# Optimization experiments

Measured on AMD Instinct MI355X. Metric: run time of the kernel, lower is better.

## Reference

```python
"""Hybrid decoder block: one layer of a parallel-branch (Griffin-style gated merge) trunk.

Layer l (pre-RMSNorm everywhere, plain residual adds):
  h  = x + 0.5 * SwiGLU_1(RMSNorm(x))                      # macaron half-step FFN (before mixing)
  u  = RMSNorm(h);  P = u @ W_in                           # ONE combined input projection
       P columns -> [pool | q | k_cmp v_cmp | k_slc v_slc | k_win v_win | nsa gates | merge gates]
  a  = causal multi-scale pooling mixer (windows 2/4/8/16 per channel group)
  b  = native sparse attention (compressed / gathered top-k blocks / sliding window), NoPE
  m  = sigmoid(gp) * (a @ W_pool_up) + sigmoid(gn) * (b @ W_nsa_up)
  h  = h + m @ W_out                                      # ONE output projection
  h  = h + 0.5 * SwiGLU_2(RMSNorm(h))                      # macaron half-step FFN (after mixing)
out = RMSNorm_final(h)
Inputs: x (BATCH, SEQ, D_MODEL) float32 and per-layer weights stacked on a leading DEPTH axis.
Output: (BATCH, SEQ, D_MODEL).
"""
import jax, jax.numpy as jnp
from jax import lax
import numpy as np

D_MODEL = 2048
BATCH = 2
SEQ = 8192
DEPTH = 1

D_FF = 5632
POOL_WINDOWS = (2, 4, 8, 16)
POOL_GROUPS = 4
POOL_GROUP_DIM = 256
POOL_WIDTH = POOL_GROUPS * POOL_GROUP_DIM
N_HEADS = 16
N_KV_GROUPS = 4
HEADS_PER_GROUP = N_HEADS // N_KV_GROUPS
HEAD_DIM = 128
Q_WIDTH = N_HEADS * HEAD_DIM
KV_WIDTH = N_KV_GROUPS * HEAD_DIM
CMP_BLOCK = 32
CMP_STRIDE = 16
CMP_HIDDEN = 256
SEL_BLOCK = 64
SEL_TOPK = 16
WINDOW = 512
NSA_Q_BLOCK = 64
N_NSA_BRANCHES = 3
FORCE_BONUS = 1000.0
IN_WIDTH = POOL_WIDTH + Q_WIDTH + 6 * KV_WIDTH + N_NSA_BRANCHES * N_HEADS + 2 * D_MODEL
RMS_EPS = 1e-6


def rms_norm(x, g):
    xf = x.astype(jnp.float32)
    y = xf * lax.rsqrt(jnp.mean(xf * xf, axis=-1, keepdims=True) + RMS_EPS)
    return (y * g.astype(jnp.float32)).astype(x.dtype)


def swiglu(x, w_gate, w_up, w_down):
    return (jax.nn.silu(x @ w_gate) * (x @ w_up)) @ w_down


def masked_softmax(s, mask):
    s = jnp.where(mask, s.astype(jnp.float32), -jnp.inf)
    m = jnp.max(s, axis=-1, keepdims=True)
    m = jnp.where(jnp.isfinite(m), m, 0.0)
    p = jnp.exp(s - m)
    return p / jnp.maximum(jnp.sum(p, axis=-1, keepdims=True), 1e-30)


def pool_mixer(xp, pool_w, pool_scale):
    B, S, _ = xp.shape
    xf = xp.astype(jnp.float32)
    csum = jnp.concatenate([jnp.zeros((B, 1, POOL_WIDTH), jnp.float32), jnp.cumsum(xf, axis=1)], axis=1)
    t = jnp.arange(S)
    outs = []
    for gi, win in enumerate(POOL_WINDOWS):
        sl = slice(gi * POOL_GROUP_DIM, (gi + 1) * POOL_GROUP_DIM)
        cg = csum[..., sl]
        lo = jnp.maximum(t + 1 - win, 0)
        cnt = jnp.minimum(t + 1, win).astype(jnp.float32)
        outs.append((cg[:, 1:] - cg[:, lo]) / cnt[None, :, None] - xf[..., sl])
    pooled = jnp.stack(outs, axis=2).astype(xp.dtype)
    y = jnp.einsum('bsgc,gcd->bsgd', pooled, pool_w).reshape(B, S, POOL_WIDTH)
    return y * pool_scale


def compress_blocks(t, pe, w1, w2):
    B, S, G, Dh = t.shape
    n_sub = CMP_BLOCK // CMP_STRIDE
    n_chunk = S // CMP_STRIDE
    n_cmp = n_chunk - n_sub + 1
    c = t.reshape(B, n_chunk, CMP_STRIDE, G, Dh)
    blocks = jnp.concatenate([c[:, i:i + n_cmp] for i in range(n_sub)], axis=2)
    blocks = blocks + pe[None, None, :, None, :]
    flat = jnp.transpose(blocks, (0, 1, 3, 2, 4)).reshape(B, n_cmp, G, CMP_BLOCK * Dh)
    return jax.nn.silu(flat @ w1) @ w2


def nsa_mixer(q, kc, vc, ks, vs, kw, vw, gate_logits, pe_k, pe_v, k_w1, k_w2, v_w1, v_w2):
    B, S = q.shape[0], q.shape[1]
    G, HPG, DH = N_KV_GROUPS, HEADS_PER_GROUP, HEAD_DIM
    q = q.reshape(B, S, G, HPG, DH) * (DH ** -0.5)
    kc, vc, ks, vs, kw, vw = [a.reshape(B, S, G, DH) for a in (kc, vc, ks, vs, kw, vw)]
    gates = jax.nn.sigmoid(gate_logits.reshape(B, S, N_NSA_BRANCHES, G, HPG))

    k_cmp = compress_blocks(kc, pe_k, k_w1, k_w2)
    v_cmp = compress_blocks(vc, pe_v, v_w1, v_w2)
    n_cmp = k_cmp.shape[1]
    cmp_start = jnp.arange(n_cmp) * CMP_STRIDE
    cmp_end = cmp_start + CMP_BLOCK - 1

    n_blk = S // SEL_BLOCK
    n_sel = min(SEL_TOPK, n_blk)
    blk = jnp.arange(n_blk)
    sel_start = blk * SEL_BLOCK
    overlap = ((cmp_start[:, None] <= sel_start[None, :] + SEL_BLOCK - 1)
               & (cmp_end[:, None] >= sel_start[None, :])).astype(jnp.float32)
    ksb = jnp.transpose(ks.reshape(B, n_blk, SEL_BLOCK, G, DH), (0, 3, 1, 2, 4))
    vsb = jnp.transpose(vs.reshape(B, n_blk, SEL_BLOCK, G, DH), (0, 3, 1, 2, 4))
    b_idx = jnp.arange(B)[:, None, None, None]
    g_idx = jnp.arange(G)[None, None, :, None]

    kwp = jnp.pad(kw, ((0, 0), (WINDOW, 0), (0, 0), (0, 0)))
    vwp = jnp.pad(vw, ((0, 0), (WINDOW, 0), (0, 0), (0, 0)))

    def q_block(i):
        s0 = i * NSA_Q_BLOCK
        qb = lax.dynamic_slice_in_dim(q, s0, NSA_Q_BLOCK, axis=1)
        gb = lax.dynamic_slice_in_dim(gates, s0, NSA_Q_BLOCK, axis=1)
        t = s0 + jnp.arange(NSA_Q_BLOCK)

        s_c = jnp.einsum('bqghd,bngd->bqghn', qb, k_cmp)
        m_c = (cmp_end[None, :] <= t[:, None])[None, :, None, None, :]
        p_c = masked_softmax(s_c, m_c)
        o_c = jnp.einsum('bqghn,bngd->bqghd', p_c.astype(v_cmp.dtype), v_cmp)

        imp = jnp.einsum('bqghn,nm->bqgm', p_c, overlap)
        cur = t // SEL_BLOCK
        valid = sel_start[None, :] <= t[:, None]
        forced = (blk[None, :] == 0) | (blk[None, :] == cur[:, None]) | (blk[None, :] == cur[:, None] - 1)
        score = jnp.where(valid[None, :, None, :],
                          imp + jnp.where(forced, FORCE_BONUS, 0.0)[None, :, None, :], -FORCE_BONUS)
        top_v, top_i = lax.top_k(score, n_sel)
        sel_ok = top_v > -1.0
        k_g = ksb[b_idx, g_idx, top_i]
        v_g = vsb[b_idx, g_idx, top_i].reshape(B, NSA_Q_BLOCK, G, n_sel * SEL_BLOCK, DH)
        s_s = jnp.einsum('bqghd,bqgnld->bqghnl', qb, k_g).reshape(B, NSA_Q_BLOCK, G, HPG, n_sel * SEL_BLOCK)
        kpos = (top_i[..., None] * SEL_BLOCK + jnp.arange(SEL_BLOCK)).reshape(B, NSA_Q_BLOCK, G, n_sel * SEL_BLOCK)
        m_s = jnp.repeat(sel_ok, SEL_BLOCK, axis=-1) & (kpos <= t[None, :, None, None])
        p_s = masked_softmax(s_s, m_s[:, :, :, None, :])
        o_s = jnp.einsum('bqghk,bqgkd->bqghd', p_s.astype(v_g.dtype), v_g)

        k_w = lax.dynamic_slice_in_dim(kwp, s0, NSA_Q_BLOCK + WINDOW, axis=1)
        v_w = lax.dynamic_slice_in_dim(vwp, s0, NSA_Q_BLOCK + WINDOW, axis=1)
        kpos_w = s0 - WINDOW + jnp.arange(NSA_Q_BLOCK + WINDOW)
        m_w = ((kpos_w[None, :] <= t[:, None]) & (kpos_w[None, :] > t[:, None] - WINDOW)
               & (kpos_w[None, :] >= 0))[None, :, None, None, :]
        s_w = jnp.einsum('bqghd,bkgd->bqghk', qb, k_w)
        p_w = masked_softmax(s_w, m_w)
        o_w = jnp.einsum('bqghk,bkgd->bqghd', p_w.astype(v_w.dtype), v_w)

        return (gb[:, :, 0, :, :, None] * o_c + gb[:, :, 1, :, :, None] * o_s
                + gb[:, :, 2, :, :, None] * o_w)

    out = lax.map(q_block, jnp.arange(S // NSA_Q_BLOCK))
    return jnp.moveaxis(out, 0, 1).reshape(B, S, Q_WIDTH)


def setup_inputs(seed: int = 0) -> dict:
    key = jax.random.key(seed)
    k = jax.random.split(key, 23)
    L = DEPTH
    f32 = jnp.float32

    def w(kk, shape, fan_in):
        return jax.random.normal(kk, shape, f32) * (fan_in ** -0.5)

    def gain(kk, shape):
        return 1.0 + 0.02 * jax.random.normal(kk, shape, f32)

    return {
        'x': jax.random.normal(k[0], (BATCH, SEQ, D_MODEL), f32),
        'ffn1_norm': gain(k[1], (L, D_MODEL)),
        'ffn1_w_gate': w(k[2], (L, D_MODEL, D_FF), D_MODEL),
        'ffn1_w_up': w(k[3], (L, D_MODEL, D_FF), D_MODEL),
        'ffn1_w_down': w(k[4], (L, D_FF, D_MODEL), D_FF),
        'mix_norm': gain(k[5], (L, D_MODEL)),
        'w_in': w(k[6], (L, D_MODEL, IN_WIDTH), D_MODEL),
        'pool_w': w(k[7], (L, POOL_GROUPS, POOL_GROUP_DIM, POOL_GROUP_DIM), POOL_GROUP_DIM),
        'pool_scale': gain(k[8], (L, POOL_WIDTH)),
        'cmp_pe_k': 0.1 * jax.random.normal(k[9], (L, CMP_BLOCK, HEAD_DIM), f32),
        'cmp_pe_v': 0.1 * jax.random.normal(k[10], (L, CMP_BLOCK, HEAD_DIM), f32),
        'cmp_k_w1': w(k[11], (L, CMP_BLOCK * HEAD_DIM, CMP_HIDDEN), CMP_BLOCK * HEAD_DIM),
        'cmp_k_w2': w(k[12], (L, CMP_HIDDEN, HEAD_DIM), CMP_HIDDEN),
        'cmp_v_w1': w(k[13], (L, CMP_BLOCK * HEAD_DIM, CMP_HIDDEN), CMP_BLOCK * HEAD_DIM),
        'cmp_v_w2': w(k[14], (L, CMP_HIDDEN, HEAD_DIM), CMP_HIDDEN),
        'w_pool_up': w(k[15], (L, POOL_WIDTH, D_MODEL), POOL_WIDTH),
        'w_nsa_up': w(k[16], (L, Q_WIDTH, D_MODEL), Q_WIDTH),
        'w_out': w(k[17], (L, D_MODEL, D_MODEL), D_MODEL),
        'ffn2_norm': gain(k[18], (L, D_MODEL)),
        'ffn2_w_gate': w(k[19], (L, D_MODEL, D_FF), D_MODEL),
        'ffn2_w_up': w(k[20], (L, D_MODEL, D_FF), D_MODEL),
        'ffn2_w_down': w(k[21], (L, D_FF, D_MODEL), D_FF),
        'final_norm': gain(k[22], (D_MODEL,)),
    }


def reference(x, ffn1_norm, ffn1_w_gate, ffn1_w_up, ffn1_w_down, mix_norm, w_in, pool_w, pool_scale,
              cmp_pe_k, cmp_pe_v, cmp_k_w1, cmp_k_w2, cmp_v_w1, cmp_v_w2, w_pool_up, w_nsa_up, w_out,
              ffn2_norm, ffn2_w_gate, ffn2_w_up, ffn2_w_down, final_norm):
    splits = np.cumsum([POOL_WIDTH, Q_WIDTH] + [KV_WIDTH] * 6 + [N_NSA_BRANCHES * N_HEADS, D_MODEL])
    h = x
    for l in range(DEPTH):
        h = h + 0.5 * swiglu(rms_norm(h, ffn1_norm[l]), ffn1_w_gate[l], ffn1_w_up[l], ffn1_w_down[l])
        u = rms_norm(h, mix_norm[l])
        proj = u @ w_in[l]
        (xp, q, kc, vc, ks, vs, kw, vw, nsa_g, g_pool, g_nsa) = jnp.split(proj, splits, axis=-1)
        a = pool_mixer(xp, pool_w[l], pool_scale[l])
        b = nsa_mixer(q, kc, vc, ks, vs, kw, vw, nsa_g, cmp_pe_k[l], cmp_pe_v[l],
                      cmp_k_w1[l], cmp_k_w2[l], cmp_v_w1[l], cmp_v_w2[l])
        merged = jax.nn.sigmoid(g_pool) * (a @ w_pool_up[l]) + jax.nn.sigmoid(g_nsa) * (b @ w_nsa_up[l])
        h = h + merged @ w_out[l]
        h = h + 0.5 * swiglu(rms_norm(h, ffn2_norm[l]), ffn2_w_gate[l], ffn2_w_up[l], ffn2_w_down[l])
    return rms_norm(h, final_norm)
```

## Files before the change

kernel.hip:

```cpp
#include <hip/hip_runtime.h>
#include <hip/hip_cooperative_groups.h>
#include <cstdio>
#include <cstdint>
namespace cg = cooperative_groups;
namespace pg8 {
#define PG8_LAS __attribute__((address_space(3)))
typedef unsigned short bf16_t;
typedef short bf16x8 __attribute__((ext_vector_type(8)));
typedef float f32x4 __attribute__((ext_vector_type(4)));
typedef unsigned u32x4 __attribute__((ext_vector_type(4)));
constexpr int BM = 256, BK = 64, HALF = 128, HTB = HALF * BK * 2  , STAGE_BYTES = 8 * HTB, NXCD = 8, WGM = 8;

__host__ __device__ __forceinline__ int lds_byte(int r, int c) { const int st = (r >> 4) * 2 + (c >> 5), rr = r & 15, cc = c & 31, ob = rr * 64 + cc * 2; return st * 1024 + (ob ^ (((ob >> 9) & 1) << 5)); }
__host__ __device__ __forceinline__ void stage_rc(int b, int& R, int& C) { const int st = b / 1024, sb = b % 1024, swz = sb ^ (((sb >> 9) & 1) << 5); R = (st >> 1) * 16 + swz / 64; C = (st & 1) * 32 + (swz % 64) / 2; }
__host__ __device__ __forceinline__ int perm32(int rho) { const int n = rho >> 4, i = rho & 15; return 8 * (i >> 2) + 4 * n + (i & 3); }

struct Unit { int pm, pn; };
struct Gemm { const bf16_t* A; const bf16_t* Bt; int M, N, K, lda, ldb; int apn  , bdiv, bbytes  ; };

struct StaticOrder {
    int nM, nN, nwg, G, c;
    __host__ __device__ void init(int M, int N, int G_, int c_) { nM = M / BM; nN = N / BM; nwg = nM * nN; G = G_; c = c_; }
    __host__ __device__ bool next(int i, Unit& u) const {
        const long L = (long)i * G + c; if (L >= nwg) return false;
        int wgid = (int)L; { const int q = nwg / NXCD, r = nwg % NXCD, xcd = wgid % NXCD, off = wgid / NXCD; wgid = (xcd < r ? xcd * (q + 1) : r * (q + 1) + (xcd - r) * q) + off; }
        const int nig = WGM * nN, gid = wgid / nig, fm = gid * WGM, gsz = (nM - fm) < WGM ? (nM - fm) : WGM;
        u.pm = fm + ((wgid % nig) % gsz); u.pn = (wgid % nig) / gsz; return true;
    }
    __device__ __forceinline__ void a_ready(const Unit&) const {}
    __device__ __forceinline__ void done(const Unit&) const {}
};

__device__ __forceinline__ unsigned cvt_pk_bf16(float lo, float hi) { unsigned r; asm volatile("v_cvt_pk_bf16_f32 %0, %1, %2" : "=v"(r) : "v"(lo), "v"(hi)); return r; }
__device__ __forceinline__ float bf_lo(unsigned w) { return __builtin_bit_cast(float, w << 16); }
__device__ __forceinline__ float bf_hi(unsigned w) { return __builtin_bit_cast(float, w & 0xffff0000u); }
__device__ __forceinline__ float sigmoidf_(float x) { return __builtin_amdgcn_rcpf(1.f + __builtin_amdgcn_exp2f(-1.4426950408889634f * x)); }
__device__ __forceinline__ float siluf_(float x) { return x * sigmoidf_(x); }
__device__ __forceinline__ u32x4 pack8(f32x4 a, f32x4 b) { u32x4 w; w.x = cvt_pk_bf16(a[0], a[1]); w.y = cvt_pk_bf16(a[2], a[3]); w.z = cvt_pk_bf16(b[0], b[1]); w.w = cvt_pk_bf16(b[2], b[3]); return w; }

template <class F> struct EpiP8 {
    static constexpr bool PERM = true, AFTER_DRAIN = false;
    F f;
    __device__ __forceinline__ void operator()(const f32x4 (&acc)[2][2][4][2], const Unit& u, int wr, int wc, int fr, int fq) const {
        const int row0 = u.pm * BM + wr * 64 + fr, col0 = u.pn * BM + wc * 32 + 8 * fq;
#pragma unroll
        for (int ai = 0; ai < 2; ++ai)
#pragma unroll
            for (int m = 0; m < 4; ++m) {
                const int row = row0 + ai * HALF + m * 16;
#pragma unroll
                for (int bj = 0; bj < 2; ++bj) f(row, col0 + bj * HALF, u.pn, acc[ai][bj][m][0], acc[ai][bj][m][1]);
            }
    }
};
struct EpiSwiglu {
    static constexpr bool PERM = true, AFTER_DRAIN = false;
    bf16_t* O; int ldc;
    __device__ __forceinline__ void operator()(const f32x4 (&acc)[2][2][4][2], const Unit& u, int wr, int wc, int fr, int fq) const {
        const int row0 = u.pm * BM + wr * 64 + fr, col0 = u.pn * HALF + wc * 32 + 8 * fq;
#pragma unroll
        for (int ai = 0; ai < 2; ++ai)
#pragma unroll
            for (int m = 0; m < 4; ++m) {
                const int row = row0 + ai * HALF + m * 16;
                f32x4 h0, h1;
#pragma unroll
                for (int j = 0; j < 4; ++j) { h0[j] = siluf_(acc[ai][0][m][0][j]) * acc[ai][1][m][0][j]; h1[j] = siluf_(acc[ai][0][m][1][j]) * acc[ai][1][m][1][j]; }
                *(u32x4*)(O + (size_t)row * ldc + col0) = pack8(h0, h1);
            }
    }
};
struct EpiResF32 {
    static constexpr bool PERM = false, AFTER_DRAIN = false;
    const float* base; float* out; int ldc; float coef;
    __device__ __forceinline__ void operator()(const f32x4 (&acc)[2][2][4][2], const Unit& u, int wr, int wc, int fr, int fq) const {
        const int row0 = u.pm * BM + wr * 64 + fr, col0 = u.pn * BM + wc * 32 + 4 * fq;
#pragma unroll
        for (int ai = 0; ai < 2; ++ai)
#pragma unroll
            for (int m = 0; m < 4; ++m) {
                const size_t off = (size_t)(row0 + ai * HALF + m * 16) * ldc + col0;
#pragma unroll
                for (int bj = 0; bj < 2; ++bj)
#pragma unroll
                    for (int n = 0; n < 2; ++n) { const f32x4 b = *(const f32x4*)(base + off + bj * HALF + n * 16); *(f32x4*)(out + off + bj * HALF + n * 16) = b + acc[ai][bj][m][n] * coef; }
            }
    }
};
template <class Epi, class Sched, bool ALIGN_EPI = false, bool SP2 = false>
__device__ __forceinline__ void gemm_phase(PG8_LAS unsigned char* lds, const Gemm g, const Sched& S, const Epi& E) {
    const int tid = threadIdx.x, wid = __builtin_amdgcn_readfirstlane(tid >> 6), lane = tid & 63, wr = wid >> 2, wc = wid & 3, fr = lane & 15, fq = lane >> 4;
    const int K = g.K, nt = K / BK;
    unsigned voffA[2], voffB[2];
#pragma unroll
    for (int i = 0; i < 2; ++i) { int R, C; stage_rc(tid * 16 + i * 8192, R, C); const int Rb = Epi::PERM ? ((R & ~31) + perm32(R & 31)) : R;
        voffA[i] = (unsigned)(R * g.lda + C) * 2u; voffB[i] = (unsigned)(Rb * g.ldb + C) * 2u; }
    const size_t kstep = (size_t)(BK * 2);
    const size_t hstepA = (size_t)HALF * g.lda * 2, hstepB = (size_t)HALF * g.ldb * 2;
    const size_t tstepA = 2 * hstepA, tstepB = 2 * hstepB;
    const unsigned ldsw = (unsigned)wid * 1024u;
    const int aoff = lds_byte(wr * 64 + fr, fq * 8), boff = lds_byte(wc * 32 + fr, fq * 8);
#define PG8_SA(b, h) (((b) * 2 + (h)) * HTB)
#define PG8_SB(b, h) ((4 + (b) * 2 + (h)) * HTB)
#define PG8_STAGE(bufoff, gbase, voff) do { _Pragma("unroll") for (int _i = 0; _i < 2; ++_i) \
        __builtin_amdgcn_global_load_lds((const unsigned*)((const char*)(gbase) + (voff)[_i]), (PG8_LAS unsigned*)(lds + (bufoff) + ldsw + _i * 8192), 16, 0, 0); } while (0)
#define PG8_LDA(dst, b, h) do { _Pragma("unroll") for (int m = 0; m < 4; ++m) _Pragma("unroll") for (int k = 0; k < 2; ++k) dst[m][k] = *(const PG8_LAS bf16x8*)(lds + PG8_SA(b, h) + aoff + m * 2048 + k * 1024); } while (0)
#define PG8_LDB(dst, b, h) do { _Pragma("unroll") for (int n = 0; n < 2; ++n) _Pragma("unroll") for (int k = 0; k < 2; ++k) dst[n][k] = *(const PG8_LAS bf16x8*)(lds + PG8_SB(b, h) + boff + n * 2048 + k * 1024); } while (0)
#define PG8_MMA(ai, bj, At, Bt) do { __builtin_amdgcn_s_setprio(1); _Pragma("unroll") for (int m = 0; m < 4; ++m) _Pragma("unroll") for (int n = 0; n < 2; ++n) _Pragma("unroll") for (int k = 0; k < 2; ++k) \
        acc[ai][bj][m][n] = __builtin_amdgcn_mfma_f32_16x16x32_bf16(Bt[n][k], At[m][k], acc[ai][bj][m][n], 0, 0, 0); __builtin_amdgcn_s_setprio(0); } while (0)
#define PG8_WAIT_V(n) asm volatile("s_waitcnt vmcnt(" #n ")" ::: "memory")
#define PG8_WAIT_L(n) asm volatile("s_waitcnt lgkmcnt(" #n ")" ::: "memory")
#define PG8_BAR __builtin_amdgcn_s_barrier()
#define PG8_SCHED __builtin_amdgcn_sched_barrier(0)
    Unit cur, nxt; int ui = 0;
    if (!S.next(0, cur)) return;
    f32x4 acc[2][2][4][2];
#pragma unroll
    for (int a = 0; a < 2; ++a)
// ... 322 lines not shown
        } else {
            if (lane < 8) { const int q = wid * 8 + lane; SELM[q * 4 + 0] = (2u << qb) - 1u; SELM[q * 4 + 1] = 0u; SELM[q * 4 + 2] = 0u; SELM[q * 4 + 3] = 0u; }
        }
        asm volatile("s_waitcnt lgkmcnt(0)" ::: "memory");
    }
    __syncthreads();
    fold<0>(o, 1.f, lds, wid, r32, hi, nullptr, false);
    {
        const bf16_t* ks = KV4 + 0 * TSTR + (size_t)bg * SEQ * D; const bf16_t* vs = KV4 + 1 * TSTR + (size_t)bg * SEQ * D;
#pragma unroll
        for (int d_ = 0; d_ < 4; ++d_) o[d_] = f32x16{};
        float m = -1e30f, l = 0.f;
        attend<2, 2>(ks, vs, 0, qb + 1, t, 0x7fffffffu, lds, qr, m, l, o, 0.f, 0.f, qb);
        fold<1>(o, l > 0.f ? gs / l : 0.f, lds, wid, r32, hi, nullptr, false);
    }
    {
        const bf16_t* kw = KV4 + 2 * TSTR + (size_t)bg * SEQ * D; const bf16_t* vw = KV4 + 3 * TSTR + (size_t)bg * SEQ * D;
#pragma unroll
        for (int d_ = 0; d_ < 4; ++d_) o[d_] = f32x16{};
        float m = -1e30f, l = 0.f;
        attend<2, 0>(kw, vw, qb >= 8 ? qb - 8 : 0, qb + 1, t, 512u, lds, qr, m, l, o, 0.f, 0.f, qb);
        fold<2>(o, l > 0.f ? gw / l : 0.f, lds, wid, r32, hi, OUT + ((size_t)b * SEQ + qb * 64) * 2048 + g * 512, do_store);
    }
    __syncthreads();
}
#undef KSWZ
#undef SBAR
}
constexpr int NWAVES = 8;
constexpr int SEQ = 8192, M = 2 * SEQ, DM = 2048, FF = 5632, INW_SRC = 10288, INW = 10496, PW = 1024;
constexpr float RMS_EPS = 1e-6f;
constexpr size_t MiB = 1u << 20;
constexpr size_t WS_WIN = 0, WS_WPU = 42 * MiB, WS_WNU = 46 * MiB, WS_WOUT = 54 * MiB, WS_POOLW = 62 * MiB, WS_CW1 = 63 * MiB, WS_CW2 = 67 * MiB;
constexpr size_t WS_PEBP = 68 * MiB, WS_PEB = 68 * MiB + 512 * 1024, WS_HIDC = 69 * MiB, WS_KVCMP = 73 * MiB;
constexpr size_t WS_WGU = 76 * MiB, WS_WD = 120 * MiB, WS_GNSA = 76 * MiB;
constexpr size_t WS_XN = 142 * MiB, WS_POOLED = 142 * MiB, WS_APOOL = 174 * MiB;
constexpr size_t WS_HID = 206 * MiB, WS_XP = 206 * MiB, WS_Q = 238 * MiB, WS_NSAG = 302 * MiB, WS_KV4 = 310 * MiB;
constexpr size_t WS_GPOOL = 382 * MiB, WS_KCVC = 446 * MiB, WS_END = 480 * MiB;
static_assert(WS_WIN + (size_t)INW * DM * 2 <= WS_WPU && WS_WGU + (size_t)2 * FF * DM * 2 <= WS_WD && WS_WD + (size_t)DM * FF * 2 <= WS_XN && WS_GNSA + (size_t)M * DM * 2 <= WS_XN, "ws map 1");
static_assert(WS_HID + (size_t)M * FF * 2 <= WS_GPOOL && WS_KV4 + (size_t)4 * M * 512 * 2 <= WS_GPOOL && WS_NSAG + (size_t)M * 256 * 2 <= WS_KV4 && WS_KCVC + (size_t)2 * M * 512 * 2 + 8192 <= WS_END, "ws map 2");
constexpr int LDS_BYTES = 147456;
#define GAS __attribute__((address_space(1)))
#define LAS __attribute__((address_space(3)))
typedef unsigned short bf16;
typedef unsigned v4u __attribute__((ext_vector_type(4)));
typedef float f32x4 __attribute__((ext_vector_type(4)));
#define LDS_WAIT() asm volatile("s_waitcnt lgkmcnt(0)" ::: "memory")
__device__ __forceinline__ unsigned f2bf(float f) { unsigned u = __builtin_bit_cast(unsigned, f); return (u + 0x7fffu + ((u >> 16) & 1u)) >> 16; }
__device__ __forceinline__ unsigned pk2(float lo, float hi) { return f2bf(lo) | (f2bf(hi) << 16); }
__device__ __forceinline__ float wave_sum(float v) {
#pragma unroll
    for (int o = 1; o < 64; o <<= 1) v += __shfl_xor(v, o);
    return v;
}
__device__ __forceinline__ void transpose_item(const float* W, int K, int N, int c0, int nvalid, bf16* WT, int drow, int k0, LAS float* scr, int lane) {
    const bool cv = (lane & 31) < nvalid;
#pragma unroll
    for (int i = 0; i < 32; ++i) { const int kk = 2 * i + (lane >> 5); scr[kk * 33 + (lane & 31)] = cv ? W[(size_t)(k0 + kk) * N + c0 + (lane & 31)] : 0.f; }
    LDS_WAIT(); asm volatile("" ::: "memory");
    const int c = lane & 7;
#pragma unroll
    for (int j = 0; j < 4; ++j) { const int n = (lane >> 3) + 8 * j; const LAS float* s = scr + (8 * c) * 33 + n;
        v4u o; o.x = pk2(s[0 * 33], s[1 * 33]); o.y = pk2(s[2 * 33], s[3 * 33]); o.z = pk2(s[4 * 33], s[5 * 33]); o.w = pk2(s[6 * 33], s[7 * 33]);
        if (n < nvalid) *(v4u*)(WT + (size_t)(drow + n) * K + k0 + 8 * c) = o; }
    LDS_WAIT(); asm volatile("" ::: "memory");
}
__device__ __forceinline__ void transpose_seg(const float* W, int K, int N, int src0, int ncols, bf16* WT, int drow0, bool gu, LAS float* scr, int lane, int gw, int NGW, int& base) {
    const int nblk = (ncols + 31) >> 5, nitems = (K >> 6) * nblk;
    int first = (gw - base) % NGW; if (first < 0) first += NGW;
    for (int it = first; it < nitems; it += NGW) {
        const int kb = it / nblk, nb = it - kb * nblk, c0 = nb * 32, nv = (ncols - c0) < 32 ? (ncols - c0) : 32;
        const int drow = gu ? (256 * (c0 >> 7) + (c0 & 127) + drow0) : (drow0 + c0);
        transpose_item(W, K, N, src0 + c0, nv, WT, drow, kb * 64, scr, lane);
    }
    base = (base + nitems) % NGW;
}
__device__ __forceinline__ void rms_row_bf16(const float* xrow, const float* g, bf16* orow, int lane) {
    const f32x4* xr = (const f32x4*)xrow + lane; const f32x4* gr = (const f32x4*)g + lane;
    f32x4 v[8]; float s = 0.f;
#pragma unroll
    for (int j = 0; j < 8; ++j) { v[j] = xr[64 * j]; s += (v[j].x * v[j].x + v[j].y * v[j].y) + (v[j].z * v[j].z + v[j].w * v[j].w); }
    const float rs = 1.f / sqrtf(wave_sum(s) * (1.f / DM) + RMS_EPS);
    unsigned long long* o8 = (unsigned long long*)orow + lane;
#pragma unroll
    for (int j = 0; j < 8; ++j) { const f32x4 gg = gr[64 * j];
        o8[64 * j] = (unsigned long long)pk2(v[j].x * rs * gg.x, v[j].y * rs * gg.y) | ((unsigned long long)pk2(v[j].z * rs * gg.z, v[j].w * rs * gg.w) << 32); }
}
__device__ __forceinline__ void rms_row_f32(float* xrow, const float* g, int lane) {
    f32x4* xr = (f32x4*)xrow + lane; const f32x4* gr = (const f32x4*)g + lane;
    f32x4 v[8]; float s = 0.f;
#pragma unroll
    for (int j = 0; j < 8; ++j) { v[j] = xr[64 * j]; s += (v[j].x * v[j].x + v[j].y * v[j].y) + (v[j].z * v[j].z + v[j].w * v[j].w); }
    const float rs = 1.f / sqrtf(wave_sum(s) * (1.f / DM) + RMS_EPS);
#pragma unroll
    for (int j = 0; j < 8; ++j) { const f32x4 gg = gr[64 * j]; xr[64 * j] = (f32x4){v[j].x * rs * gg.x, v[j].y * rs * gg.y, v[j].z * rs * gg.z, v[j].w * rs * gg.w}; }
}
using pg8::u32x4;
struct FWin {
    bf16 *XP, *Q, *KCVC, *KV4, *GPOOL, *GNSA, *NSAG;
    __device__ __forceinline__ void operator()(int row, int col, int pn, pg8::f32x4 v0, pg8::f32x4 v1) const {
        const u32x4 w = pg8::pack8(v0, v1); bf16* dst;
        if (pn < 4) dst = XP + (size_t)row * 1024 + col;
        else if (pn < 12) dst = Q + (size_t)row * 2048 + (col - 1024);
        else if (pn < 24) { const int c = col - 3072, tensor = c >> 9, g = (c >> 7) & 3, d = c & 127, b = row >> 13, t = row & 8191;
            dst = (tensor < 2 ? KCVC + (size_t)tensor * 8 * SEQ * 128 : KV4 + (size_t)(tensor - 2) * 8 * SEQ * 128) + ((size_t)(b * 4 + g) * SEQ + t) * 128 + d; }
        else if (pn < 32) dst = GPOOL + (size_t)row * 2048 + (col - 6144);
        else if (pn < 40) dst = GNSA + (size_t)row * 2048 + (col - 8192);
        else dst = NSAG + (size_t)row * 256 + (col - 10240);
        *(u32x4*)dst = w;
    }
};
struct FSiluBias { bf16* O; const float* bias;
    __device__ __forceinline__ void operator()(int row, int col, int pn, pg8::f32x4 v0, pg8::f32x4 v1) const {
        const float* bp = bias + ((row >> 12) << 8) + col; const pg8::f32x4 b0 = *(const pg8::f32x4*)bp, b1 = *(const pg8::f32x4*)(bp + 4);
#pragma unroll
        for (int j = 0; j < 4; ++j) { v0[j] = pg8::siluf_(v0[j] + b0[j]); v1[j] = pg8::siluf_(v1[j] + b1[j]); }
        *(u32x4*)(O + (size_t)row * 256 + col) = pg8::pack8(v0, v1);
    }
};
struct FStore128 { bf16* O;
    __device__ __forceinline__ void operator()(int row, int col, int pn, pg8::f32x4 v0, pg8::f32x4 v1) const {
        if (col < 128) *(u32x4*)(O + (size_t)row * 128 + col) = pg8::pack8(v0, v1);
    }
};
struct FPool { bf16* O; const float* scale;
    __device__ __forceinline__ void operator()(int row, int col, int pn, pg8::f32x4 v0, pg8::f32x4 v1) const {
        const pg8::f32x4 s0 = *(const pg8::f32x4*)(scale + col), s1 = *(const pg8::f32x4*)(scale + col + 4);
        *(u32x4*)(O + (size_t)row * PW + col) = pg8::pack8(v0 * s0, v1 * s1);
    }
};
struct FGate { bf16* MG; const bf16* Gt; bool add;
    __device__ __forceinline__ void operator()(int row, int col, int pn, pg8::f32x4 v0, pg8::f32x4 v1) const {
        const size_t off = (size_t)row * DM + col;
        const u32x4 gw = *(const u32x4*)(Gt + off);
        pg8::f32x4 r0, r1;
        r0[0] = pg8::sigmoidf_(pg8::bf_lo(gw.x)) * v0[0]; r0[1] = pg8::sigmoidf_(pg8::bf_hi(gw.x)) * v0[1]; r0[2] = pg8::sigmoidf_(pg8::bf_lo(gw.y)) * v0[2]; r0[3] = pg8::sigmoidf_(pg8::bf_hi(gw.y)) * v0[3];
        r1[0] = pg8::sigmoidf_(pg8::bf_lo(gw.z)) * v1[0]; r1[1] = pg8::sigmoidf_(pg8::bf_hi(gw.z)) * v1[1]; r1[2] = pg8::sigmoidf_(pg8::bf_lo(gw.w)) * v1[2]; r1[3] = pg8::sigmoidf_(pg8::bf_hi(gw.w)) * v1[3];
        if (add) { const u32x4 mw = *(const u32x4*)(MG + off);
            r0[0] += pg8::bf_lo(mw.x); r0[1] += pg8::bf_hi(mw.x); r0[2] += pg8::bf_lo(mw.y); r0[3] += pg8::bf_hi(mw.y);
            r1[0] += pg8::bf_lo(mw.z); r1[1] += pg8::bf_hi(mw.z); r1[2] += pg8::bf_lo(mw.w); r1[3] += pg8::bf_hi(mw.w); }
        *(u32x4*)(MG + off) = pg8::pack8(r0, r1);
    }
};

struct Args { const float* in[23]; float* out; unsigned char* ws; int ph_lo, ph_hi; };
enum { I_X = 0, I_F1N, I_F1G, I_F1U, I_F1D, I_MIXN, I_WIN, I_POOLW, I_POOLS, I_PEK, I_PEV, I_CKW1, I_CKW2, I_CVW1, I_CVW2, I_WPU, I_WNU, I_WOUT, I_F2N, I_F2G, I_F2U, I_F2D, I_FINN };
constexpr int N_PHASES = 14;

template <class Epi> __device__ __forceinline__ void run_gemm(LAS unsigned char* lds, const bf16* A, int lda, const bf16* Bt, int ldb, int Mr, int N, int K, int G, int c, const Epi& E, int apn = 0, int bdiv = 1 << 30, int bbytes = 0) {
    pg8::Gemm g{A, Bt, Mr, N, K, lda, ldb, apn, bdiv, bbytes}; pg8::StaticOrder S; S.init(Mr, N, G, c);
    pg8::gemm_phase<Epi, pg8::StaticOrder, true, true>(lds, g, S, E);
    __syncthreads();
}

__global__ void __launch_bounds__(NWAVES * 64, 2) mk_fwd(Args a) {
    extern __shared__ __attribute__((aligned(16))) unsigned char lds_raw[];
    LAS unsigned char* lds = (LAS unsigned char*)lds_raw;
    const int tid = threadIdx.x, lane = tid & 63, wave = __builtin_amdgcn_readfirstlane(tid >> 6);
    const int G = gridDim.x, bx = blockIdx.x;
    const int vcu = (G % 8 == 0) ? (bx % 8) * (G / 8) + bx / 8 : bx;
    const int gw = vcu * NWAVES + wave, NGW = G * NWAVES;
    unsigned char* ws = a.ws;
    bf16* Win_t = (bf16*)(ws + WS_WIN); bf16* Wpu_t = (bf16*)(ws + WS_WPU); bf16* Wnu_t = (bf16*)(ws + WS_WNU); bf16* Wout_t = (bf16*)(ws + WS_WOUT);
    bf16* Poolw_t = (bf16*)(ws + WS_POOLW); bf16* Cw1_t = (bf16*)(ws + WS_CW1); bf16* Cw2_t = (bf16*)(ws + WS_CW2);
    float* PEBP = (float*)(ws + WS_PEBP); float* PEB = (float*)(ws + WS_PEB);
    bf16* HIDC = (bf16*)(ws + WS_HIDC); bf16* KVCMP = (bf16*)(ws + WS_KVCMP);
    bf16* Wgu_t = (bf16*)(ws + WS_WGU); bf16* Wd_t = (bf16*)(ws + WS_WD); bf16* GNSA = (bf16*)(ws + WS_GNSA);
    bf16* XN = (bf16*)(ws + WS_XN); bf16* POOLED = (bf16*)(ws + WS_POOLED); bf16* APOOL = (bf16*)(ws + WS_APOOL);
    bf16* HID = (bf16*)(ws + WS_HID); bf16* XP = (bf16*)(ws + WS_XP); bf16* Q = (bf16*)(ws + WS_Q); bf16* KV4 = (bf16*)(ws + WS_KV4); bf16* KCVC = (bf16*)(ws + WS_KCVC); bf16* NSAG = (bf16*)(ws + WS_NSAG);
    bf16* GPOOL = (bf16*)(ws + WS_GPOOL);
    float* H = a.out;
    const int lo = a.ph_lo, hi = a.ph_hi;
#ifndef MK_PHASE_MASK
#define MK_PHASE_MASK 0x3fff
#endif
#define IN(k) (((MK_PHASE_MASK >> (k)) & 1) && lo <= (k) && (k) < hi)
#ifndef MK_REP_MASK
#define MK_REP_MASK 0
#endif
#define REP(k) ((MK_REP_MASK >> (k)) & 1)
#define SEAM(k) do { if (IN(k) && IN((k) + 1)) { __syncthreads(); cg::this_grid().sync(); } } while (0)
    LAS float* scr = (LAS float*)(lds + wave * 16384);

    if (IN(0)) for (int rep = 0; rep <= REP(0); ++rep) {
        int base = 0;
        transpose_seg(a.in[I_F1G], DM, FF, 0, FF, Wgu_t, 0, true, scr, lane, gw, NGW, base);
        transpose_seg(a.in[I_F1U], DM, FF, 0, FF, Wgu_t, 128, true, scr, lane, gw, NGW, base);
        transpose_seg(a.in[I_F1D], FF, DM, 0, DM, Wd_t, 0, false, scr, lane, gw, NGW, base);
        transpose_seg(a.in[I_WIN], DM, INW_SRC, 0, 6144, Win_t, 0, false, scr, lane, gw, NGW, base);
        transpose_seg(a.in[I_WIN], DM, INW_SRC, 6192, 2048, Win_t, 6144, false, scr, lane, gw, NGW, base);
        transpose_seg(a.in[I_WIN], DM, INW_SRC, 8240, 2048, Win_t, 8192, false, scr, lane, gw, NGW, base);
        transpose_seg(a.in[I_WIN], DM, INW_SRC, 6144, 48, Win_t, 10240, false, scr, lane, gw, NGW, base);
        transpose_seg(a.in[I_WPU], PW, DM, 0, DM, Wpu_t, 0, false, scr, lane, gw, NGW, base);
        transpose_seg(a.in[I_WNU], DM, DM, 0, DM, Wnu_t, 0, false, scr, lane, gw, NGW, base);
        transpose_seg(a.in[I_WOUT], DM, DM, 0, DM, Wout_t, 0, false, scr, lane, gw, NGW, base);
        for (int gi = 0; gi < 4; ++gi) transpose_seg(a.in[I_POOLW] + (size_t)gi * 65536, 256, 256, 0, 256, Poolw_t + (size_t)gi * 65536, 0, false, scr, lane, gw, NGW, base);
        transpose_seg(a.in[I_CKW1], 4096, 256, 0, 256, Cw1_t, 0, false, scr, lane, gw, NGW, base);
        transpose_seg(a.in[I_CVW1], 4096, 256, 0, 256, Cw1_t + (size_t)256 * 4096, 0, false, scr, lane, gw, NGW, base);
        transpose_seg(a.in[I_CKW2], 256, 128, 0, 128, Cw2_t, 0, false, scr, lane, gw, NGW, base);
        transpose_seg(a.in[I_CVW2], 256, 128, 0, 128, Cw2_t + 65536, 0, false, scr, lane, gw, NGW, base);
        for (int m = gw; m < M; m += NGW) rms_row_bf16(a.in[I_X] + (size_t)m * DM, a.in[I_F1N], XN + (size_t)m * DM, lane);
        for (int task = gw; task < 256; task += NGW) {
            const int tensor = task >> 7, chunk = (task >> 2) & 31, col = (task & 3) * 64 + lane;
            const float* pe = a.in[tensor ? I_PEV : I_PEK] + chunk * 128; const float* w1 = a.in[tensor ? I_CVW1 : I_CKW1] + (size_t)chunk * 128 * 256 + col;
            float acc = 0.f;
#pragma unroll 8
            for (int k = 0; k < 128; ++k) acc += pe[k] * w1[(size_t)k * 256];
            PEBP[(tensor * 32 + chunk) * 256 + col] = acc;
        }
    }
    SEAM(0);
    if (IN(1)) for (int rep = 0; rep <= REP(1); ++rep) { pg8::EpiSwiglu E{HID, FF}; run_gemm(lds, XN, DM, Wgu_t, DM, M, 2 * FF, DM, G, bx, E); }
    SEAM(1);
    if (IN(2)) for (int rep = 0; rep <= REP(2); ++rep) { pg8::EpiResF32 E{a.in[I_X], H, DM, 0.5f}; run_gemm(lds, HID, FF, Wd_t, FF, M, DM, FF, G, bx, E); }
    SEAM(2);
    if (IN(3)) for (int rep = 0; rep <= REP(3); ++rep) {
        for (int m = gw; m < M; m += NGW) rms_row_bf16(H + (size_t)m * DM, a.in[I_MIXN], XN + (size_t)m * DM, lane);
        if (bx == 0) { float s = 0.f; for (int c = 0; c < 32; ++c) s += PEBP[((tid >> 8) * 32 + c) * 256 + (tid & 255)]; PEB[tid] = s; }
    }
    SEAM(3);
    if (IN(4)) for (int rep = 0; rep <= REP(4); ++rep) { pg8::EpiP8<FWin> E{FWin{XP, Q, KCVC, KV4, GPOOL, GNSA, NSAG}}; run_gemm(lds, XN, DM, Win_t, DM, M, INW, DM, G, bx, E); }
    SEAM(4);
    if (IN(5)) for (int rep = 0; rep <= REP(5); ++rep) {
        { pg8::EpiP8<FSiluBias> E{FSiluBias{HIDC, PEB}}; run_gemm(lds, KCVC, 2048, Cw1_t, 4096, 8192, 256, 4096, G, bx, E, 0, 16, 256 * 4096 * 2); }
        const int nthr = G * NWAVES * 64;
        for (int idx = vcu * 512 + tid; idx < M * 128; idx += nthr) {
            const int row = idx >> 7, c8 = (idx & 127) * 8, win = 2 << (c8 >> 8), t = row & (SEQ - 1), n = (t + 1) < win ? (t + 1) : win;
            float acc[8] = {0.f, 0.f, 0.f, 0.f, 0.f, 0.f, 0.f, 0.f}, x0[8];
            for (int j = 0; j < n; ++j) { const v4u w = *(const v4u*)(XP + (size_t)(row - j) * PW + c8);
                const float f[8] = {pg8::bf_lo(w.x), pg8::bf_hi(w.x), pg8::bf_lo(w.y), pg8::bf_hi(w.y), pg8::bf_lo(w.z), pg8::bf_hi(w.z), pg8::bf_lo(w.w), pg8::bf_hi(w.w)};
#pragma unroll
                for (int e = 0; e < 8; ++e) { acc[e] += f[e]; if (j == 0) x0[e] = f[e]; } }
            const float inv = 1.f / (float)n;
            v4u o; o.x = pk2(acc[0] * inv - x0[0], acc[1] * inv - x0[1]); o.y = pk2(acc[2] * inv - x0[2], acc[3] * inv - x0[3]);
            o.z = pk2(acc[4] * inv - x0[4], acc[5] * inv - x0[5]); o.w = pk2(acc[6] * inv - x0[6], acc[7] * inv - x0[7]);
            *(v4u*)(POOLED + (size_t)row * PW + c8) = o;
        }
    }
    SEAM(5);
    if (IN(6)) for (int rep = 0; rep <= REP(6); ++rep) {
        { pg8::EpiP8<FPool> E{FPool{APOOL, a.in[I_POOLS]}}; run_gemm(lds, POOLED, PW, Poolw_t, 256, M, PW, 256, G, bx, E, 256 * 2); }
        { pg8::EpiP8<FStore128> E{FStore128{KVCMP}}; run_gemm(lds, HIDC, 256, Cw2_t, 256, 8192, 256, 256, G, bx, E, 0, 16, 65536 * 2); }
    }
    SEAM(6);
    if (IN(7)) {
        { pg8::EpiP8<FGate> E{FGate{GPOOL, GPOOL, false}}; run_gemm(lds, APOOL, PW, Wpu_t, PW, M, DM, PW, G, bx, E); }
        for (int rep = REP(7) ? 0 : 1; rep < 2; ++rep)
        for (int it = vcu; it < 1024; it += G) {
            const int c = it & 255, k = it >> 8, bg = c >> 5, i = c & 31;
            const int qb = (k == 0) ? i : (k == 1) ? 63 - i : (k == 2) ? 64 + i : 127 - i;
            nsa::nsa_unit(bg >> 2, bg & 3, qb, Q, KV4, KVCMP, KVCMP + (size_t)4096 * 128, NSAG, Q, (char*)lds_raw, rep == 1 || a.ph_lo != 0);
        }
    }
    SEAM(7);
    if (IN(8)) { pg8::EpiP8<FGate> E{FGate{GPOOL, GNSA, true}}; run_gemm(lds, Q, DM, Wnu_t, DM, M, DM, DM, G, bx, E); }
    SEAM(8);
    if (IN(9)) { pg8::EpiResF32 E{H, H, DM, 1.0f}; run_gemm(lds, GPOOL, DM, Wout_t, DM, M, DM, DM, G, bx, E); }
    SEAM(9);
    if (IN(10)) for (int rep = 0; rep <= REP(10); ++rep) {
        int base = 0;
        transpose_seg(a.in[I_F2G], DM, FF, 0, FF, Wgu_t, 0, true, scr, lane, gw, NGW, base);
        transpose_seg(a.in[I_F2U], DM, FF, 0, FF, Wgu_t, 128, true, scr, lane, gw, NGW, base);
        transpose_seg(a.in[I_F2D], FF, DM, 0, DM, Wd_t, 0, false, scr, lane, gw, NGW, base);
        for (int m = gw; m < M; m += NGW) rms_row_bf16(H + (size_t)m * DM, a.in[I_F2N], XN + (size_t)m * DM, lane);
    }
    SEAM(10);
    if (IN(11)) for (int rep = 0; rep <= REP(11); ++rep) { pg8::EpiSwiglu E{HID, FF}; run_gemm(lds, XN, DM, Wgu_t, DM, M, 2 * FF, DM, G, bx, E); }
    SEAM(11);
    if (IN(12)) { pg8::EpiResF32 E{H, H, DM, 0.5f}; run_gemm(lds, HID, FF, Wd_t, FF, M, DM, FF, G, bx, E); }
    SEAM(12);
    if (IN(13)) { for (int m = gw; m < M; m += NGW) rms_row_f32(H + (size_t)m * DM, a.in[I_FINN], lane); }
#undef IN
#undef SEAM
}

#ifndef MK_ONE_LAUNCH
#define MK_ONE_LAUNCH 1
#endif
extern "C" void kernel_launch(void* const* d_in, const int* in_sizes, int n_in, void* d_out, int out_size, void* d_ws, size_t ws_size, hipStream_t stream) {
    static int grid = 0;
    if (grid == 0) {
        if (n_in != 23 || out_size != M * DM || ws_size < WS_END) { fprintf(stderr, "kernel_launch: unexpected shapes (n_in %d out %d ws %zu)\n", n_in, out_size, ws_size); grid = -1; return; }
        int dev = 0, cus = 0, per_cu = 0;
        (void)hipGetDevice(&dev); (void)hipDeviceGetAttribute(&cus, hipDeviceAttributeMultiprocessorCount, dev);
        if (hipFuncSetAttribute((const void*)mk_fwd, hipFuncAttributeMaxDynamicSharedMemorySize, LDS_BYTES) != hipSuccess) { fprintf(stderr, "kernel_launch: hipFuncSetAttribute failed\n"); grid = -1; return; }
        if (hipOccupancyMaxActiveBlocksPerMultiprocessor(&per_cu, (const void*)mk_fwd, NWAVES * 64, LDS_BYTES) != hipSuccess || per_cu < 1) { fprintf(stderr, "kernel_launch: occupancy query says %d\n", per_cu); per_cu = 1; }
        (void)hipGetLastError();
        grid = cus > 0 ? cus : 256;
    }
    if (grid < 0) return;
    Args a{};
    for (int i = 0; i < 23; ++i) a.in[i] = (const float*)d_in[i];
    a.out = (float*)d_out; a.ws = (unsigned char*)d_ws;
#if MK_ONE_LAUNCH
    a.ph_lo = 0; a.ph_hi = N_PHASES;
    void* args[] = {&a};
    hipError_t e = hipLaunchCooperativeKernel((const void*)mk_fwd, dim3(grid), dim3(NWAVES * 64), args, LDS_BYTES, stream);
    if (e != hipSuccess) fprintf(stderr, "kernel_launch: cooperative launch failed: %s (grid %d)\n", hipGetErrorString(e), grid);
#else
    for (int p = 0; p < N_PHASES; ++p) { a.ph_lo = p; a.ph_hi = p + 1; hipLaunchKernelGGL(mk_fwd, dim3(grid), dim3(NWAVES * 64), LDS_BYTES, stream, a); }
#endif
}
```

Measured before the change: 4.590 ms.

## Fold RMSNorm row scaling into GEMM epilogues and fuse residual-norm stats

Removes the standalone RMSNorm passes before the mixer input projection and the second FFN. The residual-add GEMM epilogues now write gain-scaled bf16 activations and atomically accumulate per-row sums of squares. The consuming GEMM epilogues apply rsqrt(mean+eps) to their accumulators, which is valid because the row scale commutes with the matmul. This cuts two grid-wide phases and seams plus a full read/write of H, at the cost of atomics, extra epilogue work, and slightly different rounding since bf16 inputs are no longer normalized before quantization.

```diff
diff --git a/kernel.hip b/kernel.hip
--- a/kernel.hip
+++ b/kernel.hip
@@ -40,7 +40,7 @@
 
 template <class F> struct EpiP8 {
     static constexpr bool PERM = true, AFTER_DRAIN = false;
-    F f;
+    F f; const float* ss;
     __device__ __forceinline__ void operator()(const f32x4 (&acc)[2][2][4][2], const Unit& u, int wr, int wc, int fr, int fq) const {
         const int row0 = u.pm * BM + wr * 64 + fr, col0 = u.pn * BM + wc * 32 + 8 * fq;
 #pragma unroll
@@ -48,14 +48,15 @@
 #pragma unroll
             for (int m = 0; m < 4; ++m) {
                 const int row = row0 + ai * HALF + m * 16;
-#pragma unroll
-                for (int bj = 0; bj < 2; ++bj) f(row, col0 + bj * HALF, u.pn, acc[ai][bj][m][0], acc[ai][bj][m][1]);
+                const float rs = ss ? __builtin_amdgcn_rsqf(ss[row] * (1.f / 2048.f) + 1e-6f) : 1.f;
+#pragma unroll
+                for (int bj = 0; bj < 2; ++bj) f(row, col0 + bj * HALF, u.pn, acc[ai][bj][m][0] * rs, acc[ai][bj][m][1] * rs);
             }
     }
 };
 struct EpiSwiglu {
     static constexpr bool PERM = true, AFTER_DRAIN = false;
-    bf16_t* O; int ldc;
+    bf16_t* O; int ldc; const float* ss;
     __device__ __forceinline__ void operator()(const f32x4 (&acc)[2][2][4][2], const Unit& u, int wr, int wc, int fr, int fq) const {
         const int row0 = u.pm * BM + wr * 64 + fr, col0 = u.pn * HALF + wc * 32 + 8 * fq;
 #pragma unroll
@@ -63,9 +64,10 @@
 #pragma unroll
             for (int m = 0; m < 4; ++m) {
                 const int row = row0 + ai * HALF + m * 16;
+                const float rs = __builtin_amdgcn_rsqf(ss[row] * (1.f / 2048.f) + 1e-6f);
                 f32x4 h0, h1;
 #pragma unroll
-                for (int j = 0; j < 4; ++j) { h0[j] = siluf_(acc[ai][0][m][0][j]) * acc[ai][1][m][0][j]; h1[j] = siluf_(acc[ai][0][m][1][j]) * acc[ai][1][m][1][j]; }
+                for (int j = 0; j < 4; ++j) { h0[j] = siluf_(acc[ai][0][m][0][j] * rs) * (acc[ai][1][m][0][j] * rs); h1[j] = siluf_(acc[ai][0][m][1][j] * rs) * (acc[ai][1][m][1][j] * rs); }
                 *(u32x4*)(O + (size_t)row * ldc + col0) = pack8(h0, h1);
             }
     }
@@ -84,6 +86,33 @@
                 for (int bj = 0; bj < 2; ++bj)
 #pragma unroll
                     for (int n = 0; n < 2; ++n) { const f32x4 b = *(const f32x4*)(base + off + bj * HALF + n * 16); *(f32x4*)(out + off + bj * HALF + n * 16) = b + acc[ai][bj][m][n] * coef; }
+            }
+    }
+};
+struct EpiResNorm {
+    static constexpr bool PERM = false, AFTER_DRAIN = false;
+    const float* base; float* out; bf16_t* xn; const float* gain; float* ss; int ldc; float coef;
+    __device__ __forceinline__ void operator()(const f32x4 (&acc)[2][2][4][2], const Unit& u, int wr, int wc, int fr, int fq) const {
+        const int row0 = u.pm * BM + wr * 64 + fr, col0 = u.pn * BM + wc * 32 + 4 * fq;
+        f32x4 gg[2][2];
+#pragma unroll
+        for (int bj = 0; bj < 2; ++bj)
+#pragma unroll
+            for (int n = 0; n < 2; ++n) gg[bj][n] = *(const f32x4*)(gain + col0 + bj * HALF + n * 16);
+#pragma unroll
+        for (int ai = 0; ai < 2; ++ai)
+#pragma unroll
+            for (int m = 0; m < 4; ++m) {
+                const int row = row0 + ai * HALF + m * 16; const size_t off = (size_t)row * ldc + col0; float s = 0.f;
+#pragma unroll
+                for (int bj = 0; bj < 2; ++bj)
+#pragma unroll
+                    for (int n = 0; n < 2; ++n) { const f32x4 h = *(const f32x4*)(base + off + bj * HALF + n * 16) + acc[ai][bj][m][n] * coef;
+                        *(f32x4*)(out + off + bj * HALF + n * 16) = h; s += (h[0] * h[0] + h[1] * h[1]) + (h[2] * h[2] + h[3] * h[3]);
+                        const f32x4 y = h * gg[bj][n]; typedef unsigned u32x2 __attribute__((ext_vector_type(2))); u32x2 w; w.x = cvt_pk_bf16(y[0], y[1]); w.y = cvt_pk_bf16(y[2], y[3]);
+                        *(u32x2*)(xn + off + bj * HALF + n * 16) = w; }
+                s += __shfl_xor(s, 16); s += __shfl_xor(s, 32);
+                if (fq == 0) atomicAdd(ss + row, s);
             }
     }
 };
@@ -472,7 +501,7 @@
 constexpr float RMS_EPS = 1e-6f;
 constexpr size_t MiB = 1u << 20;
 constexpr size_t WS_WIN = 0, WS_WPU = 42 * MiB, WS_WNU = 46 * MiB, WS_WOUT = 54 * MiB, WS_POOLW = 62 * MiB, WS_CW1 = 63 * MiB, WS_CW2 = 67 * MiB;
-constexpr size_t WS_PEBP = 68 * MiB, WS_PEB = 68 * MiB + 512 * 1024, WS_HIDC = 69 * MiB, WS_KVCMP = 73 * MiB;
+constexpr size_t WS_PEBP = 68 * MiB, WS_PEB = 68 * MiB + 512 * 1024, WS_SS = 68 * MiB + 768 * 1024  , WS_HIDC = 69 * MiB, WS_KVCMP = 73 * MiB;
 constexpr size_t WS_WGU = 76 * MiB, WS_WD = 120 * MiB, WS_GNSA = 76 * MiB;
 constexpr size_t WS_XN = 142 * MiB, WS_POOLED = 142 * MiB, WS_APOOL = 174 * MiB;
 constexpr size_t WS_HID = 206 * MiB, WS_XP = 206 * MiB, WS_Q = 238 * MiB, WS_NSAG = 302 * MiB, WS_KV4 = 310 * MiB;
@@ -526,6 +555,17 @@
     for (int j = 0; j < 8; ++j) { const f32x4 gg = gr[64 * j];
         o8[64 * j] = (unsigned long long)pk2(v[j].x * rs * gg.x, v[j].y * rs * gg.y) | ((unsigned long long)pk2(v[j].z * rs * gg.z, v[j].w * rs * gg.w) << 32); }
 }
+__device__ __forceinline__ void xg_row_bf16(const float* xrow, const float* g, bf16* orow, float* ssp, int lane) {
+    const f32x4* xr = (const f32x4*)xrow + lane; const f32x4* gr = (const f32x4*)g + lane;
+    f32x4 v[8]; float s = 0.f;
+#pragma unroll
+    for (int j = 0; j < 8; ++j) { v[j] = xr[64 * j]; s += (v[j].x * v[j].x + v[j].y * v[j].y) + (v[j].z * v[j].z + v[j].w * v[j].w); }
+    s = wave_sum(s); if (lane == 0) *ssp = s;
+    unsigned long long* o8 = (unsigned long long*)orow + lane;
+#pragma unroll
+    for (int j = 0; j < 8; ++j) { const f32x4 gg = gr[64 * j];
+        o8[64 * j] = (unsigned long long)pk2(v[j].x * gg.x, v[j].y * gg.y) | ((unsigned long long)pk2(v[j].z * gg.z, v[j].w * gg.w) << 32); }
+}
 __device__ __forceinline__ void rms_row_f32(float* xrow, const float* g, int lane) {
     f32x4* xr = (f32x4*)xrow + lane; const f32x4* gr = (const f32x4*)g + lane;
     f32x4 v[8]; float s = 0.f;
@@ -585,7 +625,7 @@
 
 struct Args { const float* in[23]; float* out; unsigned char* ws; int ph_lo, ph_hi; };
 enum { I_X = 0, I_F1N, I_F1G, I_F1U, I_F1D, I_MIXN, I_WIN, I_POOLW, I_POOLS, I_PEK, I_PEV, I_CKW1, I_CKW2, I_CVW1, I_CVW2, I_WPU, I_WNU, I_WOUT, I_F2N, I_F2G, I_F2U, I_F2D, I_FINN };
-constexpr int N_PHASES = 14;
+constexpr int N_PHASES = 12;
 
 template <class Epi> __device__ __forceinline__ void run_gemm(LAS unsigned char* lds, const bf16* A, int lda, const bf16* Bt, int ldb, int Mr, int N, int K, int G, int c, const Epi& E, int apn = 0, int bdiv = 1 << 30, int bbytes = 0) {
     pg8::Gemm g{A, Bt, Mr, N, K, lda, ldb, apn, bdiv, bbytes}; pg8::StaticOrder S; S.init(Mr, N, G, c);
@@ -603,7 +643,7 @@
     unsigned char* ws = a.ws;
     bf16* Win_t = (bf16*)(ws + WS_WIN); bf16* Wpu_t = (bf16*)(ws + WS_WPU); bf16* Wnu_t = (bf16*)(ws + WS_WNU); bf16* Wout_t = (bf16*)(ws + WS_WOUT);
     bf16* Poolw_t = (bf16*)(ws + WS_POOLW); bf16* Cw1_t = (bf16*)(ws + WS_CW1); bf16* Cw2_t = (bf16*)(ws + WS_CW2);
-    float* PEBP = (float*)(ws + WS_PEBP); float* PEB = (float*)(ws + WS_PEB);
+    float* PEBP = (float*)(ws + WS_PEBP); float* PEB = (float*)(ws + WS_PEB); float* SS0 = (float*)(ws + WS_SS); float* SS1 = SS0 + M; float* SS2 = SS1 + M;
     bf16* HIDC = (bf16*)(ws + WS_HIDC); bf16* KVCMP = (bf16*)(ws + WS_KVCMP);
     bf16* Wgu_t = (bf16*)(ws + WS_WGU); bf16* Wd_t = (bf16*)(ws + WS_WD); bf16* GNSA = (bf16*)(ws + WS_GNSA);
     bf16* XN = (bf16*)(ws + WS_XN); bf16* POOLED = (bf16*)(ws + WS_POOLED); bf16* APOOL = (bf16*)(ws + WS_APOOL);
@@ -612,7 +652,7 @@
     float* H = a.out;
     const int lo = a.ph_lo, hi = a.ph_hi;
 #ifndef MK_PHASE_MASK
-#define MK_PHASE_MASK 0x3fff
+#define MK_PHASE_MASK 0xfff
 #endif
 #define IN(k) (((MK_PHASE_MASK >> (k)) & 1) && lo <= (k) && (k) < hi)
 #ifndef MK_REP_MASK
@@ -639,7 +679,8 @@
         transpose_seg(a.in[I_CVW1], 4096, 256, 0, 256, Cw1_t + (size_t)256 * 4096, 0, false, scr, lane, gw, NGW, base);
         transpose_seg(a.in[I_CKW2], 256, 128, 0, 128, Cw2_t, 0, false, scr, lane, gw, NGW, base);
         transpose_seg(a.in[I_CVW2], 256, 128, 0, 128, Cw2_t + 65536, 0, false, scr, lane, gw, NGW, base);
-        for (int m = gw; m < M; m += NGW) rms_row_bf16(a.in[I_X] + (size_t)m * DM, a.in[I_F1N], XN + (size_t)m * DM, lane);
+        for (int m = gw; m < M; m += NGW) xg_row_bf16(a.in[I_X] + (size_t)m * DM, a.in[I_F1N], XN + (size_t)m * DM, SS0 + m, lane);
+        for (int i = vcu * 512 + tid; i < 2 * M; i += G * 512) SS1[i] = 0.f;
         for (int task = gw; task < 256; task += NGW) {
             const int tensor = task >> 7, chunk = (task >> 2) & 31, col = (task & 3) * 64 + lane;
             const float* pe = a.in[tensor ? I_PEV : I_PEK] + chunk * 128; const float* w1 = a.in[tensor ? I_CVW1 : I_CKW1] + (size_t)chunk * 128 * 256 + col;
@@ -650,19 +691,16 @@
         }
     }
     SEAM(0);
-    if (IN(1)) for (int rep = 0; rep <= REP(1); ++rep) { pg8::EpiSwiglu E{HID, FF}; run_gemm(lds, XN, DM, Wgu_t, DM, M, 2 * FF, DM, G, bx, E); }
+    if (IN(1)) for (int rep = 0; rep <= REP(1); ++rep) { pg8::EpiSwiglu E{HID, FF, SS0}; run_gemm(lds, XN, DM, Wgu_t, DM, M, 2 * FF, DM, G, bx, E); }
     SEAM(1);
-    if (IN(2)) for (int rep = 0; rep <= REP(2); ++rep) { pg8::EpiResF32 E{a.in[I_X], H, DM, 0.5f}; run_gemm(lds, HID, FF, Wd_t, FF, M, DM, FF, G, bx, E); }
+    if (IN(2)) { pg8::EpiResNorm E{a.in[I_X], H, XN, a.in[I_MIXN], SS1, DM, 0.5f}; run_gemm(lds, HID, FF, Wd_t, FF, M, DM, FF, G, bx, E); }
     SEAM(2);
     if (IN(3)) for (int rep = 0; rep <= REP(3); ++rep) {
-        for (int m = gw; m < M; m += NGW) rms_row_bf16(H + (size_t)m * DM, a.in[I_MIXN], XN + (size_t)m * DM, lane);
-        if (bx == 0) { float s = 0.f; for (int c = 0; c < 32; ++c) s += PEBP[((tid >> 8) * 32 + c) * 256 + (tid & 255)]; PEB[tid] = s; }
-    }
+        if (bx == G - 1) { float s = 0.f; for (int c = 0; c < 32; ++c) s += PEBP[((tid >> 8) * 32 + c) * 256 + (tid & 255)]; PEB[tid] = s; }
+        pg8::EpiP8<FWin> E{FWin{XP, Q, KCVC, KV4, GPOOL, GNSA, NSAG}, SS1}; run_gemm(lds, XN, DM, Win_t, DM, M, INW, DM, G, bx, E); }
     SEAM(3);
-    if (IN(4)) for (int rep = 0; rep <= REP(4); ++rep) { pg8::EpiP8<FWin> E{FWin{XP, Q, KCVC, KV4, GPOOL, GNSA, NSAG}}; run_gemm(lds, XN, DM, Win_t, DM, M, INW, DM, G, bx, E); }
-    SEAM(4);
-    if (IN(5)) for (int rep = 0; rep <= REP(5); ++rep) {
-        { pg8::EpiP8<FSiluBias> E{FSiluBias{HIDC, PEB}}; run_gemm(lds, KCVC, 2048, Cw1_t, 4096, 8192, 256, 4096, G, bx, E, 0, 16, 256 * 4096 * 2); }
+    if (IN(4)) for (int rep = 0; rep <= REP(4); ++rep) {
+        { pg8::EpiP8<FSiluBias> E{FSiluBias{HIDC, PEB}, nullptr}; run_gemm(lds, KCVC, 2048, Cw1_t, 4096, 8192, 256, 4096, G, bx, E, 0, 16, 256 * 4096 * 2); }
         const int nthr = G * NWAVES * 64;
         for (int idx = vcu * 512 + tid; idx < M * 128; idx += nthr) {
             const int row = idx >> 7, c8 = (idx & 127) * 8, win = 2 << (c8 >> 8), t = row & (SEQ - 1), n = (t + 1) < win ? (t + 1) : win;
@@ -677,39 +715,38 @@
             *(v4u*)(POOLED + (size_t)row * PW + c8) = o;
         }
     }
+    SEAM(4);
+    if (IN(5)) for (int rep = 0; rep <= REP(5); ++rep) {
+        { pg8::EpiP8<FPool> E{FPool{APOOL, a.in[I_POOLS]}, nullptr}; run_gemm(lds, POOLED, PW, Poolw_t, 256, M, PW, 256, G, bx, E, 256 * 2); }
+        { pg8::EpiP8<FStore128> E{FStore128{KVCMP}, nullptr}; run_gemm(lds, HIDC, 256, Cw2_t, 256, 8192, 256, 256, G, bx, E, 0, 16, 65536 * 2); }
+    }
     SEAM(5);
-    if (IN(6)) for (int rep = 0; rep <= REP(6); ++rep) {
-        { pg8::EpiP8<FPool> E{FPool{APOOL, a.in[I_POOLS]}}; run_gemm(lds, POOLED, PW, Poolw_t, 256, M, PW, 256, G, bx, E, 256 * 2); }
-        { pg8::EpiP8<FStore128> E{FStore128{KVCMP}}; run_gemm(lds, HIDC, 256, Cw2_t, 256, 8192, 256, 256, G, bx, E, 0, 16, 65536 * 2); }
-    }
-    SEAM(6);
-    if (IN(7)) {
-        { pg8::EpiP8<FGate> E{FGate{GPOOL, GPOOL, false}}; run_gemm(lds, APOOL, PW, Wpu_t, PW, M, DM, PW, G, bx, E); }
-        for (int rep = REP(7) ? 0 : 1; rep < 2; ++rep)
+    if (IN(6)) {
+        { pg8::EpiP8<FGate> E{FGate{GPOOL, GPOOL, false}, nullptr}; run_gemm(lds, APOOL, PW, Wpu_t, PW, M, DM, PW, G, bx, E); }
+        for (int rep = REP(6) ? 0 : 1; rep < 2; ++rep)
         for (int it = vcu; it < 1024; it += G) {
             const int c = it & 255, k = it >> 8, bg = c >> 5, i = c & 31;
             const int qb = (k == 0) ? i : (k == 1) ? 63 - i : (k == 2) ? 64 + i : 127 - i;
             nsa::nsa_unit(bg >> 2, bg & 3, qb, Q, KV4, KVCMP, KVCMP + (size_t)4096 * 128, NSAG, Q, (char*)lds_raw, rep == 1 || a.ph_lo != 0);
         }
     }
+    SEAM(6);
+    if (IN(7)) { pg8::EpiP8<FGate> E{FGate{GPOOL, GNSA, true}, nullptr}; run_gemm(lds, Q, DM, Wnu_t, DM, M, DM, DM, G, bx, E); }
     SEAM(7);
-    if (IN(8)) { pg8::EpiP8<FGate> E{FGate{GPOOL, GNSA, true}}; run_gemm(lds, Q, DM, Wnu_t, DM, M, DM, DM, G, bx, E); }
-    SEAM(8);
-    if (IN(9)) { pg8::EpiResF32 E{H, H, DM, 1.0f}; run_gemm(lds, GPOOL, DM, Wout_t, DM, M, DM, DM, G, bx, E); }
-    SEAM(9);
-    if (IN(10)) for (int rep = 0; rep <= REP(10); ++rep) {
+    if (IN(8)) {
         int base = 0;
         transpose_seg(a.in[I_F2G], DM, FF, 0, FF, Wgu_t, 0, true, scr, lane, gw, NGW, base);
         transpose_seg(a.in[I_F2U], DM, FF, 0, FF, Wgu_t, 128, true, scr, lane, gw, NGW, base);
         transpose_seg(a.in[I_F2D], FF, DM, 0, DM, Wd_t, 0, false, scr, lane, gw, NGW, base);
-        for (int m = gw; m < M; m += NGW) rms_row_bf16(H + (size_t)m * DM, a.in[I_F2N], XN + (size_t)m * DM, lane);
-    }
+        __syncthreads();
+        pg8::EpiResNorm E{H, H, XN, a.in[I_F2N], SS2, DM, 1.0f}; run_gemm(lds, GPOOL, DM, Wout_t, DM, M, DM, DM, G, bx, E);
+    }
+    SEAM(8);
+    if (IN(9)) for (int rep = 0; rep <= REP(9); ++rep) { pg8::EpiSwiglu E{HID, FF, SS2}; run_gemm(lds, XN, DM, Wgu_t, DM, M, 2 * FF, DM, G, bx, E); }
+    SEAM(9);
+    if (IN(10)) { pg8::EpiResF32 E{H, H, DM, 0.5f}; run_gemm(lds, HID, FF, Wd_t, FF, M, DM, FF, G, bx, E); }
     SEAM(10);
-    if (IN(11)) for (int rep = 0; rep <= REP(11); ++rep) { pg8::EpiSwiglu E{HID, FF}; run_gemm(lds, XN, DM, Wgu_t, DM, M, 2 * FF, DM, G, bx, E); }
-    SEAM(11);
-    if (IN(12)) { pg8::EpiResF32 E{H, H, DM, 0.5f}; run_gemm(lds, HID, FF, Wd_t, FF, M, DM, FF, G, bx, E); }
-    SEAM(12);
-    if (IN(13)) { for (int m = gw; m < M; m += NGW) rms_row_f32(H + (size_t)m * DM, a.in[I_FINN], lane); }
+    if (IN(11)) { for (int m = gw; m < M; m += NGW) rms_row_f32(H + (size_t)m * DM, a.in[I_FINN], lane); }
 #undef IN
 #undef SEAM
 }
```

Result: no change. 4.558 ms (-0.7%).
